# Kernel tuning notes

Hardware: AMD Instinct MI355X
Metric: run time of the kernel (lower is better)

The kernel has to match this reference:

```python
"""Hybrid decoder trunk: DEPTH layers of one pre-RMSNorm mixer sub-layer with two parallel
causal token-mixer branches (chunkwise multi-scale retention, differential attention with
ALiBi and QK-norm), each widened with a SiLU gate path, projected to D_MODEL, merged by
per-channel sigmoid gates computed from the normalised input, then one output projection.

Inputs:
  x               (BATCH, SEQ, D_MODEL)          residual stream
  norm_g          (DEPTH, D_MODEL)               pre-RMSNorm gains
  w_in            (DEPTH, D_MODEL, N_IN)         single combined input projection
  ret_norm_g      (DEPTH, RET_V)                 retention per-head output norm gains
  ret_w_o         (DEPTH, RET_V, D_MODEL)        retention branch -> D_MODEL
  diff_q_norm_g   (DEPTH, DIFF_DK)               QK-norm gain for queries
  diff_k_norm_g   (DEPTH, DIFF_DK)               QK-norm gain for keys
  diff_lq1/lk1/lq2/lk2 (DEPTH, DIFF_DK)          lambda re-parameterisation vectors
  diff_sub_norm_g (DEPTH, DIFF_V)                differential attention per-head output norm gains
  diff_w_o        (DEPTH, DIFF_V, D_MODEL)       diff-attention branch -> D_MODEL
  w_out           (DEPTH, D_MODEL, D_MODEL)      single output projection
Output: (BATCH, SEQ, D_MODEL)
"""
import math
import jax, jax.numpy as jnp
from jax import lax
import numpy as np

D_MODEL = 1024
BATCH = 4
SEQ = 4096
DEPTH = 2

RET_HEADS = 8
RET_DK = 64
RET_DV = 128
RET_CHUNK = 128
DIFF_HEADS = 8
DIFF_DK = 64
DIFF_DV = 2 * DIFF_DK
Q_BLOCK = 128
EPS = 1e-6

RET_QK = RET_HEADS * RET_DK
RET_V = RET_HEADS * RET_DV
DIFF_QK = DIFF_HEADS * 2 * DIFF_DK
DIFF_V = DIFF_HEADS * DIFF_DV
IN_SPLITS = (RET_QK, RET_QK, RET_V, RET_V, DIFF_QK, DIFF_QK, DIFF_V, DIFF_V, D_MODEL, D_MODEL)
N_IN = 2 * RET_QK + 2 * RET_V + 2 * DIFF_QK + 2 * DIFF_V + 2 * D_MODEL


def rms_norm(x, g):
    xf = x.astype(jnp.float32)
    xf = xf * lax.rsqrt(jnp.mean(xf * xf, axis=-1, keepdims=True) + EPS)
    return xf * g.astype(jnp.float32)


def retention(q, k, v):
    """Chunkwise-recurrent multi-scale retention. q,k: (B,S,H,dk), v: (B,S,H,dv)."""
    B, S, H, dk = q.shape
    dv = v.shape[-1]
    C = RET_CHUNK
    n = S // C
    log_gamma = jnp.log1p(-jnp.exp2(-5.0 - jnp.arange(H, dtype=jnp.float32)))
    pos = jnp.arange(C, dtype=jnp.float32)
    rel = pos[:, None] - pos[None, :]
    inner_decay = jnp.where(rel >= 0, jnp.exp(jnp.maximum(rel, 0.0)[None] * log_gamma[:, None, None]), 0.0)
    q_decay = jnp.exp((pos + 1.0)[None] * log_gamma[:, None])
    k_decay = jnp.exp((C - 1.0 - pos)[None] * log_gamma[:, None])
    chunk_decay = jnp.exp(C * log_gamma)

    def to_chunks(t):
        return t.astype(jnp.float32).reshape(B, n, C, H, t.shape[-1]).transpose(1, 0, 3, 2, 4)

    qc = to_chunks(q)
    kc = to_chunks(k) * (dk ** -0.5)
    vc = to_chunks(v)

    def step(state, inp):
        qi, ki, vi = inp
        scores = jnp.einsum('bhnd,bhmd->bhnm', qi, ki) * inner_decay
        out = (jnp.einsum('bhnm,bhme->bhne', scores, vi)
               + jnp.einsum('bhnd,bhde->bhne', qi, state) * q_decay[..., None])
        state = (state * chunk_decay[:, None, None]
                 + jnp.einsum('bhmd,bhme->bhde', ki * k_decay[..., None], vi))
        return state, out

    state0 = jnp.zeros((B, H, dk, dv), jnp.float32)
    _, out = lax.scan(step, state0, (qc, kc, vc))
    return out.transpose(1, 0, 3, 2, 4).reshape(B, S, H, dv)


def diff_attention(q, k, v, lam):
    """Causal differential attention with ALiBi. q,k: (B,S,H,2,dk), v: (B,S,H,dv)."""
    B, S, H, _, dk = q.shape
    slopes = jnp.exp2(-8.0 * jnp.arange(1, H + 1, dtype=jnp.float32) / H)
    q = q.astype(jnp.float32) * (dk ** -0.5)
    k = k.astype(jnp.float32)
    v = v.astype(jnp.float32)
    outs = []
    for i in range(S // Q_BLOCK):
        start, end = i * Q_BLOCK, (i + 1) * Q_BLOCK
        qb = q[:, start:end]
        kb = k[:, :end]
        vb = v[:, :end]
        dist = (jnp.arange(start, end)[:, None] - jnp.arange(end)[None, :]).astype(jnp.float32)
        s = jnp.einsum('bqhjd,bkhjd->bhjqk', qb, kb) - slopes[None, :, None, None, None] * dist
        s = jnp.where(dist >= 0, s, -jnp.inf)
        p = jax.nn.softmax(s, axis=-1)
        a = p[:, :, 0] - lam * p[:, :, 1]
        outs.append(jnp.einsum('bhqk,bkhe->bqhe', a, vb))
    return jnp.concatenate(outs, axis=1)


def setup_inputs(seed: int = 0) -> dict:
    key = jax.random.key(seed)
    ks = jax.random.split(key, 15)
    f32 = jnp.float32
    n = lambda k, s: jax.random.normal(k, s, f32)
    return {
        "x": n(ks[0], (BATCH, SEQ, D_MODEL)),
        "norm_g": 1.0 + 0.02 * n(ks[1], (DEPTH, D_MODEL)),
        "w_in": n(ks[2], (DEPTH, D_MODEL, N_IN)) * D_MODEL ** -0.5,
        "ret_norm_g": 1.0 + 0.02 * n(ks[3], (DEPTH, RET_V)),
        "ret_w_o": n(ks[4], (DEPTH, RET_V, D_MODEL)) * RET_V ** -0.5,
        "diff_q_norm_g": 1.0 + 0.02 * n(ks[5], (DEPTH, DIFF_DK)),
        "diff_k_norm_g": 1.0 + 0.02 * n(ks[6], (DEPTH, DIFF_DK)),
        "diff_lq1": 0.1 * n(ks[7], (DEPTH, DIFF_DK)),
        "diff_lk1": 0.1 * n(ks[8], (DEPTH, DIFF_DK)),
        "diff_lq2": 0.1 * n(ks[9], (DEPTH, DIFF_DK)),
        "diff_lk2": 0.1 * n(ks[10], (DEPTH, DIFF_DK)),
        "diff_sub_norm_g": 1.0 + 0.02 * n(ks[11], (DEPTH, DIFF_V)),
        "diff_w_o": n(ks[12], (DEPTH, DIFF_V, D_MODEL)) * DIFF_V ** -0.5,
        "w_out": n(ks[13], (DEPTH, D_MODEL, D_MODEL)) * D_MODEL ** -0.5,
    }


def reference(x, norm_g, w_in, ret_norm_g, ret_w_o, diff_q_norm_g, diff_k_norm_g,
              diff_lq1, diff_lk1, diff_lq2, diff_lk2, diff_sub_norm_g, diff_w_o, w_out):
    B, S, _ = x.shape
    split_idx = [int(v) for v in np.cumsum(IN_SPLITS)[:-1]]
    for l in range(DEPTH):
        h = rms_norm(x, norm_g[l]).astype(x.dtype)
        z = jnp.einsum('bsd,dn->bsn', h, w_in[l])
        (q_r, k_r, v_r, gate_r, q_d, k_d, v_d, gate_d,
         mg_r, mg_d) = jnp.split(z, split_idx, axis=-1)

        o_r = retention(q_r.reshape(B, S, RET_HEADS, RET_DK),
                        k_r.reshape(B, S, RET_HEADS, RET_DK),
                        v_r.reshape(B, S, RET_HEADS, RET_DV))
        o_r = rms_norm(o_r, ret_norm_g[l].reshape(RET_HEADS, RET_DV)).reshape(B, S, RET_V)
        o_r = (o_r * jax.nn.silu(gate_r.astype(jnp.float32))).astype(x.dtype)
        y_r = jnp.einsum('bse,ed->bsd', o_r, ret_w_o[l])

        lam_init = 0.8 - 0.6 * math.exp(-0.3 * l)
        lam = (jnp.exp(jnp.sum(diff_lq1[l].astype(jnp.float32) * diff_lk1[l].astype(jnp.float32)))
               - jnp.exp(jnp.sum(diff_lq2[l].astype(jnp.float32) * diff_lk2[l].astype(jnp.float32)))
               + lam_init)
        qd = rms_norm(q_d.reshape(B, S, DIFF_HEADS, 2, DIFF_DK), diff_q_norm_g[l])
        kd = rms_norm(k_d.reshape(B, S, DIFF_HEADS, 2, DIFF_DK), diff_k_norm_g[l])
        o_d = diff_attention(qd, kd, v_d.reshape(B, S, DIFF_HEADS, DIFF_DV), lam)
        o_d = rms_norm(o_d, diff_sub_norm_g[l].reshape(DIFF_HEADS, DIFF_DV)) * (1.0 - lam_init)
        o_d = (o_d.reshape(B, S, DIFF_V) * jax.nn.silu(gate_d.astype(jnp.float32))).astype(x.dtype)
        y_d = jnp.einsum('bse,ed->bsd', o_d, diff_w_o[l])

        m = jax.nn.sigmoid(mg_r) * y_r + jax.nn.sigmoid(mg_d) * y_d
        x = (x + jnp.einsum('bsd,de->bse', m, w_out[l])).astype(x.dtype)
    return x
```

## Files before the change

kernel.hip:

```cpp
#include <hip/hip_runtime.h>
#include <cstdio>
#include <cstdint>
#include <cstddef>

constexpr int DM = 1024, BATCH = 4, SEQ = 4096, DEPTH = 2, T = BATCH * SEQ, NIN = 9216;
constexpr float EPS = 1e-6f;
constexpr float LOG2E = 1.4426950408889634f;

typedef unsigned short bf16;
typedef short bf16x8 __attribute__((ext_vector_type(8)));
typedef float f32x4 __attribute__((ext_vector_type(4)));
typedef unsigned u32x4 __attribute__((ext_vector_type(4)));
#define LAS __attribute__((address_space(3)))
#define GAS __attribute__((address_space(1)))

__device__ __forceinline__ float bf2f(bf16 v) { return __uint_as_float(((unsigned)v) << 16); }
__device__ __forceinline__ unsigned f2bf_u(float f) { unsigned u = __float_as_uint(f); return (u + 0x7fffu + ((u >> 16) & 1u)) >> 16; }
__device__ __forceinline__ bf16 f2bf(float f) { return (bf16)f2bf_u(f); }
__device__ __forceinline__ unsigned pk2(float lo, float hi) { return f2bf_u(lo) | (f2bf_u(hi) << 16); }
typedef float f32x2_t __attribute__((ext_vector_type(2))); typedef __bf16 bf16x2_t __attribute__((ext_vector_type(2)));
__device__ __forceinline__ unsigned cvt_pk_bf16(float lo, float hi) { f32x2_t v = {lo, hi}; bf16x2_t b = __builtin_convertvector(v, bf16x2_t); return __builtin_bit_cast(unsigned, b); }
__device__ __forceinline__ float fast_sigmoid(float v) { return __builtin_amdgcn_rcpf(1.0f + __builtin_amdgcn_exp2f(-v * LOG2E)); }
__device__ __forceinline__ float lo_bf(unsigned w) { return __uint_as_float(w << 16); }
__device__ __forceinline__ float hi_bf(unsigned w) { return __uint_as_float(w & 0xffff0000u); }

constexpr size_t MiB = 1u << 20;
constexpr size_t WS_CTL = 0, CTL_ZERO_BYTES = 64 * 1024;
constexpr size_t WS_WIN = 1 * MiB, WS_WRO = 19 * MiB, WS_WDO = 21 * MiB, WS_WOUT = 23 * MiB;
constexpr size_t WS_H = 25 * MiB, WS_QR = 57 * MiB, WS_KR = 73 * MiB, WS_VR = 89 * MiB, WS_SGR = 121 * MiB, WS_QD = 153 * MiB, WS_KD = 185 * MiB,
                 WS_VD = 217 * MiB, WS_SGD = 249 * MiB;
constexpr size_t WS_W1 = 281 * MiB;
constexpr size_t WS_END = 287 * MiB;
constexpr size_t WS_MBUF = 57 * MiB;
constexpr size_t WS_MBF = WS_VD;
constexpr size_t WS_SMGR = WS_QD, WS_SMGD = WS_KD;
constexpr int CW_BAR = 4096;

namespace pg8 {
constexpr int BM = 256, BK = 64, HALF = 128, HTB = HALF * BK * 2, STAGE_BYTES = 8 * HTB, NXCD = 8, WGM = 8;
__host__ __device__ __forceinline__ int lds_byte(int r, int c) { const int st = (r >> 4) * 2 + (c >> 5), rr = r & 15, cc = c & 31, ob = rr * 64 + cc * 2; return st * 1024 + (ob ^ (((ob >> 9) & 1) << 5)); }
__host__ __device__ __forceinline__ void stage_rc(int b, int& R, int& C) { const int st = b / 1024, sb = b % 1024, swz = sb ^ (((sb >> 9) & 1) << 5); R = (st >> 1) * 16 + swz / 64; C = (st & 1) * 32 + (swz % 64) / 2; }
__host__ __device__ __forceinline__ int perm32(int rho) { const int n = rho >> 4, i = rho & 15; return 8 * (i >> 2) + 4 * n + (i & 3); }

struct Unit { int pm, pn, kind; const char* a; const char* b; };

__device__ __forceinline__ void tile_of(int L, int nM, int nN, int& pm, int& pn) {
    const int nwg = nM * nN; int wgid = L;
    { const int q = nwg / NXCD, r = nwg % NXCD, xcd = wgid % NXCD, off = wgid / NXCD; wgid = (xcd < r ? xcd * (q + 1) : r * (q + 1) + (xcd - r) * q) + off; }
    const int nig = WGM * nN, gid = wgid / nig, fm = gid * WGM, gsz = (nM - fm) < WGM ? (nM - fm) : WGM;
    pm = fm + ((wgid % nig) % gsz); pn = (wgid % nig) / gsz;
}

template <class Epi, class Sched, bool ALIGN_EPI, bool SP2>
// ... 225 lines not shown
                    for (int bj = 0; bj < 2; ++bj) { pre[m][bj][0] = *(const f32x4*)(xin + ro + 32 * bj); pre[m][bj][1] = *(const f32x4*)(xin + ro + 32 * bj + 4); } }
#pragma unroll
                for (int m = 0; m < 4; ++m) { const size_t ro = (size_t)(row0 + ai * 128 + m * 16) * 1024 + cb;
#pragma unroll
                    for (int bj = 0; bj < 2; ++bj) { *(f32x4*)(xout + ro + 32 * bj) = pre[m][bj][0] + acc[ai][bj][m][0]; *(f32x4*)(xout + ro + 32 * bj + 4) = pre[m][bj][1] + acc[ai][bj][m][1]; } }
                asm volatile("" ::: "memory");
            }
        }
    }
};

struct SchedG1A {
    const char* A; const char* B; int G, c;
    __device__ __forceinline__ bool next(int i, pg8::Unit& u) const {
        const int L = i * G + c; if (L >= 64 * 28) return false;
        int pm, pg; pg8::tile_of(L, 64, 28, pm, pg);
        u.pm = pm; u.a = A + (size_t)pm * TSTEP; u.b = B + (size_t)pg * TSTEP;
        if (pg < 2) { u.kind = K_QR; u.pn = pg; } else if (pg < 4) { u.kind = K_KR; u.pn = pg - 2; } else if (pg < 8) { u.kind = K_VR; u.pn = pg - 4; } else if (pg < 12) { u.kind = K_SGR; u.pn = pg - 8; }
        else if (pg < 16) { u.kind = K_QD; u.pn = pg - 12; } else if (pg < 20) { u.kind = K_KD; u.pn = pg - 16; } else if (pg < 24) { u.kind = K_VD; u.pn = pg - 20; } else { u.kind = K_SGD; u.pn = pg - 24; }
        return true;
    }
};
struct SchedP34 {
    const char *ws, *Wro; int c;
    __device__ __forceinline__ bool next(int i, pg8::Unit& u) const {
        if (i >= 4) return false;
        const char* H = ws + WS_H; const char* OR = ws + WS_SGR; const char* OD = ws + WS_SGD; const char* Win = ws + WS_WIN; const char* Wdo = Wro + 2 * MiB;
        int pm, pn; pg8::tile_of(c, 64, 4, pm, pn); u.pm = pm; u.pn = pn;
        if (i == 0) { u.kind = K_MGR; u.a = H + (size_t)pm * TSTEP; u.b = Win + (size_t)(28 + pn) * TSTEP; }
        else if (i == 1) { u.kind = K_MGD; u.a = H + (size_t)pm * TSTEP; u.b = Win + (size_t)(32 + pn) * TSTEP; }
        else if (i == 2) { u.kind = K_YR; u.a = OR + (size_t)pm * TSTEP; u.b = Wro + (size_t)pn * TSTEP; }
        else { u.kind = K_YD; u.a = OD + (size_t)pm * TSTEP; u.b = Wdo + (size_t)pn * TSTEP; }
        return true;
    }
};
struct SchedG4 {
    const char *Mb, *Wout; int c;
    __device__ __forceinline__ bool next(int i, pg8::Unit& u) const {
        if (i >= 1) return false;
        int pm, pn; pg8::tile_of(c, 64, 4, pm, pn); u.pm = pm; u.pn = pn; u.kind = K_OUT; u.a = Mb + (size_t)pm * TSTEP; u.b = Wout + (size_t)pn * TSTEP; return true;
    }
};


namespace att {
typedef float f32x16 __attribute__((ext_vector_type(16)));
typedef short s16x4 __attribute__((ext_vector_type(4)));
typedef short v4i16_t __attribute__((ext_vector_type(4)));
constexpr int SLOT_OFF = 65536, SLOT_BYTES = 32768, V_OFF = 16384;
__device__ __forceinline__ int crow(int r, int hi) { return (r & 3) + 8 * (r >> 2) + 4 * hi; }
// ... 50 lines not shown
                const bf16x8 kfa = *(LAS const bf16x8*)(slot + koff + (2 * d0) * 1024), kfb = *(LAS const bf16x8*)(slot + koff + (8 + 2 * d0) * 1024);
                const bf16x8 qfa = *(LAS const bf16x8*)(lds + qoff + d0 * 1024), qfb = *(LAS const bf16x8*)(lds + qoff + (4 + d0) * 1024);
                pA = ATT_MFMA(kfa, qfa, pA); pB = ATT_MFMA(kfb, qfb, pB);
            }
            bf16x8 vf[4][2];
#pragma unroll
            for (int eb = 0; eb < 4; ++eb)
#pragma unroll
                for (int ks = 0; ks < 2; ++ks) { const s16x4 vlo = vtr(slot + voff + eb * 4096 + ks * 1024), vhi = vtr(slot + voff + eb * 4096 + ks * 1024 + 512);
                    vf[eb][ks] = (bf16x8){vlo[0], vlo[1], vlo[2], vlo[3], vhi[0], vhi[1], vhi[2], vhi[3]}; }
            u32x4 pwA[2], pwB[2];
            { float s = 0.f;
#pragma unroll
              for (int r = 0; r < 16; ++r) { pA[r] = __builtin_amdgcn_exp2f(pA[r]); s += pA[r]; }
              lsum[0] += s;
#pragma unroll
              for (int i = 0; i < 4; ++i) { pwA[0][i] = cvt_pk_bf16(pA[2 * i], pA[2 * i + 1]); pwA[1][i] = cvt_pk_bf16(pA[8 + 2 * i], pA[9 + 2 * i]); } }
            { float s = 0.f;
#pragma unroll
              for (int r = 0; r < 16; ++r) { pB[r] = __builtin_amdgcn_exp2f(pB[r]); s += pB[r]; }
              lsum[1] += s;
#pragma unroll
              for (int i = 0; i < 4; ++i) { pwB[0][i] = cvt_pk_bf16(pB[2 * i], pB[2 * i + 1]); pwB[1][i] = cvt_pk_bf16(pB[8 + 2 * i], pB[9 + 2 * i]); } }
#pragma unroll
            for (int eb = 0; eb < 4; ++eb)
#pragma unroll
                for (int ks = 0; ks < 2; ++ks) {
                    O[0][eb] = ATT_MFMA(vf[eb][ks], __builtin_bit_cast(bf16x8, pwA[ks]), O[0][eb]);
                    O[1][eb] = ATT_MFMA(vf[eb][ks], __builtin_bit_cast(bf16x8, pwB[ks]), O[1][eb]);
                }
        }
        __syncthreads();
    }
    lsum[0] += __shfl_xor(lsum[0], 32); lsum[1] += __shfl_xor(lsum[1], 32);
    LAS float* dump = (LAS float*)(lds + rg * 32768);
    LAS float* lx = (LAS float*)(lds + 131072 + rg * 1024);
    if (kg == 1) {
#pragma unroll
        for (int j = 0; j < 2; ++j)
#pragma unroll
            for (int eb = 0; eb < 4; ++eb)
#pragma unroll
                for (int r = 0; r < 16; ++r) dump[((j * 4 + eb) * 16 + r) * 64 + lane] = O[j][eb][r];
        lx[lane] = lsum[0]; lx[64 + lane] = lsum[1];
    }
    asm volatile("s_waitcnt lgkmcnt(0)" ::: "memory");
    __syncthreads();
    if (kg == 0) {
#pragma unroll
        for (int j = 0; j < 2; ++j)
#pragma unroll
            for (int eb = 0; eb < 4; ++eb)
                {
// ... 145 lines not shown
#pragma unroll
            for (int g = 0; g < 4; ++g) *(LAS unsigned long long*)(lds + OST + (32 * ib + r32) * 256 + (64 * eh + 32 * eb + 8 * g + 4 * hi) * 2) =
                (unsigned long long)cvt_pk_bf16(O[eb][4 * g], O[eb][4 * g + 1]) | ((unsigned long long)cvt_pk_bf16(O[eb][4 * g + 2], O[eb][4 * g + 3]) << 32);
        asm volatile("s_waitcnt lgkmcnt(0)" ::: "memory"); __builtin_amdgcn_s_barrier(); asm volatile("" ::: "memory");
#pragma unroll
        for (int g = 0; g < 4; ++g) { unsigned long long v = (unsigned long long)cvt_pk_bf16(sblk[4 * g], sblk[4 * g + 1]) | ((unsigned long long)cvt_pk_bf16(sblk[4 * g + 2], sblk[4 * g + 3]) << 32);
            *(LAS unsigned long long*)(lds + ST + (32 * ebo + r32) * 128 + (32 * dh + 8 * g + 4 * hi) * 2) = v; }
#pragma unroll
        for (int k = 0; k < 4; ++k) { const int row = prow + 32 * k; const LAS float* rp = (const LAS float*)(lds + RED) + row * 2;
            const float rs = __builtin_amdgcn_rsqf((rp[0] + rp[1]) * (1.0f / 128.0f) + EPS);
            const u32x4 ov = *(LAS const u32x4*)(lds + OST + row * 256 + pcol * 2); const u32x4 gg = gt[k];
            u32x4 res;
            res.x = cvt_pk_bf16(lo_bf(ov.x) * rs * gA[0] * lo_bf(gg.x), hi_bf(ov.x) * rs * gA[1] * hi_bf(gg.x));
            res.y = cvt_pk_bf16(lo_bf(ov.y) * rs * gA[2] * lo_bf(gg.y), hi_bf(ov.y) * rs * gA[3] * hi_bf(gg.y));
            res.z = cvt_pk_bf16(lo_bf(ov.z) * rs * gB[0] * lo_bf(gg.z), hi_bf(ov.z) * rs * gB[1] * hi_bf(gg.z));
            res.w = cvt_pk_bf16(lo_bf(ov.w) * rs * gB[2] * lo_bf(gg.w), hi_bf(ov.w) * rs * gB[3] * hi_bf(gg.w));
            *(u32x4*)(SGR + (t0 + row) * 1024 + h * 128 + pcol) = res; }
    }
    __syncthreads();
#undef RET_STAGE
}
}

__device__ const unsigned short att_order[1024] = {223, 255, 479, 511, 735, 767, 991, 1023, 222, 254, 478, 510, 734, 766, 990, 1022, 221, 253, 477, 509, 733, 765, 989, 1021, 220, 252, 476, 508, 732, 764, 988, 1020, 219, 251, 475, 507, 731, 763, 987, 1019, 218, 250, 474, 506, 730, 762, 986, 1018, 217, 249, 473, 505, 729, 761, 985, 1017, 216, 248, 472, 504, 728, 760, 984, 1016, 215, 247, 471, 503, 727, 759, 983, 1015, 214, 246, 470, 502, 726, 758, 982, 1014, 213, 245, 469, 501, 725, 757, 981, 1013, 212, 244, 468, 500, 724, 756, 980, 1012, 179, 180, 181, 182, 183, 184, 185, 186, 187, 188, 189, 190, 191, 211, 243, 435, 436, 437, 438, 439, 440, 441, 442, 443, 444, 445, 446, 447, 467, 499, 691, 692, 693, 694, 695, 696, 697, 698, 699, 700, 701, 702, 703, 723, 755, 947, 948, 949, 950, 951, 952, 953, 954, 955, 956, 957, 958, 959, 979, 1011, 178, 210, 242, 434, 466, 498, 690, 722, 754, 946, 978, 1010, 177, 209, 241, 433, 465, 497, 689, 721, 753, 945, 977, 1009, 176, 208, 240, 432, 464, 496, 688, 720, 752, 944, 976, 1008, 175, 207, 239, 431, 463, 495, 687, 719, 751, 943, 975, 1007, 174, 206, 238, 430, 462, 494, 686, 718, 750, 942, 974, 1006, 173, 205, 237, 429, 461, 493, 685, 717, 749, 941, 973, 1005, 172, 204, 236, 428, 460, 492, 684, 716, 748, 940, 972, 1004, 171, 203, 235, 427, 459, 491, 683, 715, 747, 939, 971, 1003, 170, 202, 234, 426, 458, 490, 682, 714, 746, 938, 970, 1002, 138, 139, 140, 141, 142, 143, 144, 145, 146, 147, 148, 149, 150, 151, 152, 153, 154, 155, 156, 157, 158, 159, 394, 395, 396, 397, 398, 399, 400, 401, 402, 403, 404, 405, 406, 407, 408, 409, 410, 411, 412, 413, 414, 415, 650, 651, 652, 653, 654, 655, 656, 657, 658, 659, 660, 661, 662, 663, 664, 665, 666, 667, 668, 669, 670, 671, 906, 907, 908, 909, 910, 911, 912, 913, 914, 915, 916, 917, 918, 919, 920, 921, 922, 923, 924, 925, 926, 927, 137, 169, 201, 233, 393, 425, 457, 489, 649, 681, 713, 745, 905, 937, 969, 1001, 136, 168, 200, 232, 392, 424, 456, 488, 648, 680, 712, 744, 904, 936, 968, 1000, 135, 167, 199, 231, 391, 423, 455, 487, 647, 679, 711, 743, 903, 935, 967, 999, 134, 166, 198, 230, 390, 422, 454, 486, 646, 678, 710, 742, 902, 934, 966, 998, 101, 102, 103, 104, 105, 106, 107, 108, 109, 110, 111, 112, 113, 114, 115, 116, 117, 118, 119, 120, 121, 122, 123, 124, 125, 126, 127, 133, 165, 197, 229, 357, 358, 359, 360, 361, 362, 363, 364, 365, 366, 367, 368, 369, 370, 371, 372, 373, 374, 375, 376, 377, 378, 379, 380, 381, 382, 383, 389, 421, 453, 485, 613, 614, 615, 616, 617, 618, 619, 620, 621, 622, 623, 624, 625, 626, 627, 628, 629, 630, 631, 632, 633, 634, 635, 636, 637, 638, 639, 645, 677, 709, 741, 869, 870, 871, 872, 873, 874, 875, 876, 877, 878, 879, 880, 881, 882, 883, 884, 885, 886, 887, 888, 889, 890, 891, 892, 893, 894, 895, 901, 933, 965, 997, 100, 132, 164, 196, 228, 356, 388, 420, 452, 484, 612, 644, 676, 708, 740, 868, 900, 932, 964, 996, 99, 131, 163, 195, 227, 355, 387, 419, 451, 483, 611, 643, 675, 707, 739, 867, 899, 931, 963, 995, 67, 68, 69, 70, 71, 72, 73, 74, 75, 76, 77, 78, 79, 80, 81, 82, 83, 84, 85, 86, 87, 88, 89, 90, 91, 92, 93, 94, 95, 323, 324, 325, 326, 327, 328, 329, 330, 331, 332, 333, 334, 335, 336, 337, 338, 339, 340, 341, 342, 343, 344, 345, 346, 347, 348, 349, 350, 351, 579, 580, 581, 582, 583, 584, 585, 586, 587, 588, 589, 590, 591, 592, 593, 594, 595, 596, 597, 598, 599, 600, 601, 602, 603, 604, 605, 606, 607, 835, 836, 837, 838, 839, 840, 841, 842, 843, 844, 845, 846, 847, 848, 849, 850, 851, 852, 853, 854, 855, 856, 857, 858, 859, 860, 861, 862, 863, 66, 98, 130, 162, 194, 226, 322, 354, 386, 418, 450, 482, 578, 610, 642, 674, 706, 738, 834, 866, 898, 930, 962, 994, 34, 35, 36, 37, 38, 39, 40, 41, 42, 43, 44, 45, 46, 47, 48, 49, 50, 51, 52, 53, 54, 55, 56, 57, 58, 59, 60, 61, 62, 63, 290, 291, 292, 293, 294, 295, 296, 297, 298, 299, 300, 301, 302, 303, 304, 305, 306, 307, 308, 309, 310, 311, 312, 313, 314, 315, 316, 317, 318, 319, 546, 547, 548, 549, 550, 551, 552, 553, 554, 555, 556, 557, 558, 559, 560, 561, 562, 563, 564, 565, 566, 567, 568, 569, 570, 571, 572, 573, 574, 575, 802, 803, 804, 805, 806, 807, 808, 809, 810, 811, 812, 813, 814, 815, 816, 817, 818, 819, 820, 821, 822, 823, 824, 825, 826, 827, 828, 829, 830, 831, 1, 2, 3, 4, 5, 6, 7, 8, 9, 10, 11, 12, 13, 14, 15, 16, 17, 18, 19, 20, 21, 22, 23, 24, 25, 26, 27, 28, 29, 30, 31, 33, 65, 97, 129, 161, 193, 225, 257, 258, 259, 260, 261, 262, 263, 264, 265, 266, 267, 268, 269, 270, 271, 272, 273, 274, 275, 276, 277, 278, 279, 280, 281, 282, 283, 284, 285, 286, 287, 289, 321, 353, 385, 417, 449, 481, 513, 514, 515, 516, 517, 518, 519, 520, 521, 522, 523, 524, 525, 526, 527, 528, 529, 530, 531, 532, 533, 534, 535, 536, 537, 538, 539, 540, 541, 542, 543, 545, 577, 609, 641, 673, 705, 737, 769, 770, 771, 772, 773, 774, 775, 776, 777, 778, 779, 780, 781, 782, 783, 784, 785, 786, 787, 788, 789, 790, 791, 792, 793, 794, 795, 796, 797, 798, 799, 801, 833, 865, 897, 929, 961, 993, 0, 32, 64, 96, 128, 160, 192, 224, 256, 288, 320, 352, 384, 416, 448, 480, 512, 544, 576, 608, 640, 672, 704, 736, 768, 800, 832, 864, 896, 928, 960, 992};
constexpr int CW_QUEUE = 2048;

#define XB_TMO      128
#define XB_XCNT(j)  (256  + 64 * (j))
#define XB_XSUB(j)  (1280 + 64 * (j))
#define XB_XGEN(j)  (2304 + 64 * (j))
#define XB_TOP      3328
#define XB_TOPGEN   3392
#define XCD_BAR_WORDS 3456
#define XB_SPIN_CAP (1u << 18)
__device__ __forceinline__ unsigned xb_ld(unsigned* p)              { return __hip_atomic_load(p, __ATOMIC_RELAXED, __HIP_MEMORY_SCOPE_AGENT); }
__device__ __forceinline__ unsigned xb_add(unsigned* p, unsigned v) { return __hip_atomic_fetch_add(p, v, __ATOMIC_RELAXED, __HIP_MEMORY_SCOPE_AGENT); }
__device__ __forceinline__ unsigned xb_xcc_id() { return (unsigned)__builtin_amdgcn_s_getreg((3 << 11) | 20) & 0xFu; }
#define XB_SPIN(cond, bar) do { unsigned _sp = 0; while (cond) { __builtin_amdgcn_s_sleep(1); \
    if ((++_sp & 255u) == 0u) { if (xb_ld(&(bar)[XB_TMO])) break; if (_sp > XB_SPIN_CAP) { atomicAdd(&(bar)[XB_TMO], 1u); break; } } } } while (0)
struct XcdBarrier { unsigned* bar; unsigned x; volatile LAS unsigned* st; };
__device__ __forceinline__ XcdBarrier xcd_barrier_post(unsigned* bar, volatile LAS unsigned* st) {
    XcdBarrier b; b.bar = bar; b.x = xb_xcc_id(); b.st = st;
    if (threadIdx.x == 0) (void)xb_add(&bar[XB_XCNT(b.x)], 1u);
    return b;
}
__device__ __forceinline__ void xcd_barrier_complete(unsigned* bar, unsigned x, unsigned& nloc, unsigned& nx) {
    const unsigned G = gridDim.x * gridDim.y * gridDim.z;
// ... 23 lines not shown
            asm volatile("s_waitcnt vmcnt(0)" ::: "memory");
            const unsigned og = xb_add(&bar[XB_TOP], 1u);
            const unsigned tg = og / nx;
            if (og + 1u == (tg + 1u) * nx) xb_add(&bar[XB_TOPGEN], 1u);
            else XB_SPIN(xb_ld(&bar[XB_TOPGEN]) == tg, bar);
            __builtin_amdgcn_fence(__ATOMIC_ACQUIRE, "agent");
            xb_add(&bar[XB_XGEN(b.x)], 1u);
            asm volatile("s_waitcnt vmcnt(0)" ::: "memory");
        } else {
            XB_SPIN(xb_ld(&bar[XB_XGEN(b.x)]) == gen, bar);
            __builtin_amdgcn_fence(__ATOMIC_ACQUIRE, "agent");
            asm volatile("s_waitcnt vmcnt(0)" ::: "memory");
        }
    }
    __syncthreads();
}

#define LDS_WAIT() asm volatile("s_waitcnt lgkmcnt(0)" ::: "memory")
__device__ __forceinline__ float wave_sum(float v) {
#pragma unroll
    for (int o = 1; o < 64; o <<= 1) v += __shfl_xor(v, o);
    return v;
}
__device__ __forceinline__ void p0_transpose_item(const float* W, int K, int N, bf16* WT, LAS float* scr, int item, int lane) {
    const int nblk = N / 32, kb = item / nblk, nb = item % nblk, k0 = 64 * kb, n0 = 32 * nb;
#pragma unroll 8
    for (int i = 0; i < 32; ++i) { const int kk = 2 * i + (lane >> 5); scr[kk * 33 + (lane & 31)] = W[(size_t)(k0 + kk) * N + n0 + (lane & 31)]; }
    LDS_WAIT(); asm volatile("" ::: "memory");
    const int c = lane & 7;
#pragma unroll
    for (int j = 0; j < 4; ++j) { const int n = (lane >> 3) + 8 * j; const LAS float* s = scr + (8 * c) * 33 + n;
        u32x4 o; o.x = pk2(s[0 * 33], s[1 * 33]); o.y = pk2(s[2 * 33], s[3 * 33]); o.z = pk2(s[4 * 33], s[5 * 33]); o.w = pk2(s[6 * 33], s[7 * 33]);
        *(GAS u32x4*)(WT + (size_t)(n0 + n) * K + k0 + 8 * c) = o; }
    LDS_WAIT(); asm volatile("" ::: "memory");
}
__device__ __forceinline__ void rms_row_to_bf16(const float* xrow, const float* g, bf16* orow, int lane) {
    const GAS f32x4* xr = (const GAS f32x4*)xrow + lane; const GAS f32x4* gr = (const GAS f32x4*)g + lane;
    f32x4 v[4]; float s = 0.f;
#pragma unroll
    for (int j = 0; j < 4; ++j) { v[j] = xr[64 * j]; s += (v[j].x * v[j].x + v[j].y * v[j].y) + (v[j].z * v[j].z + v[j].w * v[j].w); }
    const float rs = 1.0f / sqrtf(wave_sum(s) * (1.f / DM) + EPS);
    GAS unsigned long long* o8 = (GAS unsigned long long*)orow + lane;
#pragma unroll
    for (int j = 0; j < 4; ++j) { const f32x4 gg = gr[64 * j];
        o8[64 * j] = (unsigned long long)pk2(v[j].x * rs * gg.x, v[j].y * rs * gg.y) | ((unsigned long long)pk2(v[j].z * rs * gg.z, v[j].w * rs * gg.w) << 32); }
}

__device__ __forceinline__ const float* in_ptr(int k) {
    typedef __attribute__((address_space(4))) const char* cptr4;
    cptr4 ka = (cptr4)__builtin_amdgcn_kernarg_segment_ptr(); cptr4 kb;
    asm volatile("s_mov_b64 %0, %1" : "=s"(kb) : "s"(ka));
    typedef const float* cfp; typedef __attribute__((address_space(4))) const cfp* cfp4;
    return *(cfp4)(kb + k * 8);
}
constexpr int NWAVES = 8;
constexpr int RING_BYTES = 131072, LDS_BYTES = 163840, LDSCTL_OFF = LDS_BYTES - 1024, MISC_OFF = LDSCTL_OFF + 320;
struct Args { const float* in[14]; float* out; unsigned char* ws; int ph_lo, ph_hi, li, pad; };
constexpr int N_PHASES = 10;

__global__ void __launch_bounds__(NWAVES * 64, 2) mk_fwd(Args args) {
    extern __shared__ __attribute__((aligned(16))) unsigned char lds_raw[];
    LAS unsigned char* lds = (LAS unsigned char*)lds_raw;
    volatile LAS unsigned* MISC = (volatile LAS unsigned*)(lds + MISC_OFF);
    const int tid = threadIdx.x, lane_k = tid & 63, wave = __builtin_amdgcn_readfirstlane(tid >> 6);
    const int G = gridDim.x, bx = blockIdx.x; const int vcu = (G % 8 == 0) ? (bx % 8) * (G / 8) + bx / 8 : bx;
    unsigned char* const ws_k = (unsigned char*)in_ptr(15);
    unsigned* ctl = (unsigned*)(ws_k + WS_CTL);
    for (int u = tid; u < (LDS_BYTES - LDSCTL_OFF) / 4; u += NWAVES * 64) ((LAS unsigned*)(lds + LDSCTL_OFF))[u] = 0u;
    __syncthreads();
    const int lo = args.ph_lo, hi = args.ph_hi;
    XcdBarrier bar; bar.bar = ctl + CW_BAR + args.li * XCD_BAR_WORDS; bar.x = 0; bar.st = nullptr;
    if (hi - lo > 1) bar = xcd_barrier_post(ctl + CW_BAR + args.li * XCD_BAR_WORDS, MISC + 8);
#define IN(k) (lo <= (k) && (k) < hi)
#define SEAM(k) do { if (IN(k) && IN((k) + 1)) xcd_barrier(bar); } while (0)

    if (IN(0)) {
        unsigned char* const ws = ws_k; int lane = lane_k; asm volatile("" : "+v"(lane));
        bf16* Wt_in = (bf16*)(ws + WS_WIN); bf16* H = (bf16*)(ws + WS_H);
        LAS float* scr = (LAS float*)(lds + wave * 16384);
        const int gw = vcu * NWAVES + wave, NGW = G * NWAVES;
        constexpr int I_IN = (DM / 64) * (NIN / 32), I_SQ = (DM / 64) * (DM / 32);
        for (int it = gw; it < I_IN + 6 * I_SQ; it += NGW) {
            int r = it;
            if (r < I_IN) { p0_transpose_item(in_ptr(2), DM, NIN, Wt_in, scr, r, lane); continue; } r -= I_IN;
            const int which = r / I_SQ, item = r % I_SQ, l = which / 3, w = which % 3;
            const float* src = (w == 0 ? in_ptr(4) : w == 1 ? in_ptr(12) : in_ptr(13)) + (size_t)l * DM * DM;
            bf16* dst = (bf16*)(ws + (l == 0 ? WS_WRO : WS_W1) + (size_t)w * 2 * MiB);
            p0_transpose_item(src, DM, DM, dst, scr, item, lane);
        }
        const float* x0 = in_ptr(0); const float* g0 = in_ptr(1);
        for (int m = gw; m < T; m += NGW) rms_row_to_bf16(x0 + (size_t)m * DM, g0, H + (size_t)m * DM, lane);
        LDS_WAIT(); __syncthreads();
    }
    SEAM(0);

#pragma unroll 1
    for (int l = 0; l < DEPTH; ++l) {
        const int pb = 1 + 5 * l;
        if (IN(pb)) {
            unsigned char* const ws = ws_k;
            Epi<0> E; E.ws = ws; E.xin = nullptr; E.xout = nullptr; E.gq = in_ptr(5) + l * 64; E.gk = in_ptr(6) + l * 64;
            SchedG1A S{(const char*)(ws + WS_H), (const char*)(ws + WS_WIN), G, bx};
            pg8::gemm_phase<Epi<0>, SchedG1A, true, true>(lds, DM, S, E);
        }
        SEAM(pb);
        if (IN(pb + 1)) {
            unsigned char* const ws = ws_k;
            float s1 = 0.f, s2 = 0.f; { const float* q1 = in_ptr(7) + l * 64; const float* k1 = in_ptr(8) + l * 64; const float* q2 = in_ptr(9) + l * 64; const float* k2 = in_ptr(10) + l * 64;
                for (int i = 0; i < 64; ++i) { s1 += q1[i] * k1[i]; s2 += q2[i] * k2[i]; } }
            const float lam_init = 0.8f - 0.6f * __expf(-0.3f * (float)l), lam = __expf(s1) - __expf(s2) + lam_init;
            const float* gsub = in_ptr(11) + l * 1024;
            float gqm = 0.f, gkm = 0.f; { const float* gq = in_ptr(5) + l * 64; const float* gk = in_ptr(6) + l * 64; for (int i = 0; i < 64; ++i) { gqm = fmaxf(gqm, fabsf(gq[i])); gkm = fmaxf(gkm, fabsf(gk[i])); } }
            const float Bnd = 1.02f * 8.0f * LOG2E * gqm * gkm;
            const float* gret = in_ptr(3) + l * 1024;
            unsigned* qhead = ctl + CW_QUEUE + 64 * l;
            for (;;) {
                if (tid == 0) MISC[16] = __hip_atomic_fetch_add(qhead, 1u, __ATOMIC_RELAXED, __HIP_MEMORY_SCOPE_AGENT);
                __syncthreads();
                const int item = (int)MISC[16];
                __syncthreads();
                if (item >= 128 + 1024) break;
                if (item < 128) { const int qt = 3 - (item >> 5), bh2 = item & 31; ret::ret_unit(lds, ws, bh2 >> 3, bh2 & 7, gret, 8 * qt, 8 * qt + 8); }
                else { const int u = att_order[item - 128], bh = u >> 5, hh = bh & 7;
                    const float wf = (2.0f * Bnd + 28.0f) / (__builtin_amdgcn_exp2f(-(float)(hh + 1)) * LOG2E);
                    att::attn_unit(lds, ws, bh >> 3, hh, u & 31, lam, 1.0f - lam_init, gsub, wf < 8192.f ? (int)wf + 1 : 8192); }
            }
        }
        SEAM(pb + 1);
        if (IN(pb + 2)) {
            unsigned char* const ws = ws_k;
            Epi<1> E; E.ws = ws; E.xin = nullptr; E.xout = nullptr; E.gq = nullptr; E.gk = nullptr;
            SchedP34 S{(const char*)ws, (const char*)(ws + (l == 0 ? WS_WRO : WS_W1)), bx};
            pg8::gemm_phase<Epi<1>, SchedP34, true, true>(lds, DM, S, E);
        }
        SEAM(pb + 2);
        if (IN(pb + 3)) {
            unsigned char* const ws = ws_k;
            Epi<2> E; E.ws = ws; E.xin = (l == 0) ? in_ptr(0) : (const float*)in_ptr(14); E.xout = (float*)in_ptr(14); E.gq = nullptr; E.gk = nullptr;
            SchedG4 S{(const char*)(ws + WS_MBF), (const char*)(ws + (l == 0 ? WS_WRO : WS_W1) + 4 * MiB), bx};
            pg8::gemm_phase<Epi<2>, SchedG4, false, true>(lds, DM, S, E);
        }
        SEAM(pb + 3);
        if (l == 0) {
            if (IN(5)) {
                unsigned char* const ws = ws_k; int lane = lane_k; asm volatile("" : "+v"(lane));
                bf16* Wt_in = (bf16*)(ws + WS_WIN); bf16* H = (bf16*)(ws + WS_H);
                LAS float* scr = (LAS float*)(lds + wave * 16384);
                const int gw = vcu * NWAVES + wave, NGW = G * NWAVES;
                constexpr int I_IN = (DM / 64) * (NIN / 32);
                const float* w1 = in_ptr(2) + (size_t)DM * NIN;
                for (int it = gw; it < I_IN; it += NGW) p0_transpose_item(w1, DM, NIN, Wt_in, scr, it, lane);
                const float* x1 = in_ptr(14); const float* g1 = in_ptr(1) + DM;
                for (int m = gw; m < T; m += NGW) rms_row_to_bf16(x1 + (size_t)m * DM, g1, H + (size_t)m * DM, lane);
                LDS_WAIT(); __syncthreads();
            }
            SEAM(5);
        }
    }
#undef IN
#undef SEAM
}

extern "C" void kernel_launch(void* const* d_in, const int* in_sizes, int n_in, void* d_out, int out_size, void* d_ws, size_t ws_size, hipStream_t stream) {
    static int ready = 0;
    if (ready == 0) {
        if (n_in != 14 || ws_size < WS_END || out_size != T * DM) { fprintf(stderr, "kernel_launch: unexpected problem (n_in %d, ws %zu, out %d)\n", n_in, ws_size, out_size); ready = -1; return; }
        if (hipFuncSetAttribute((const void*)mk_fwd, hipFuncAttributeMaxDynamicSharedMemorySize, LDS_BYTES) != hipSuccess) { fprintf(stderr, "kernel_launch: hipFuncSetAttribute failed\n"); ready = -1; return; }
        ready = 1;
    }
    if (ready < 0) return;
    (void)hipMemsetAsync((char*)d_ws + WS_CTL, 0, CTL_ZERO_BYTES, stream);
    Args a{};
    for (int i = 0; i < 14; ++i) a.in[i] = (const float*)d_in[i];
    a.out = (float*)d_out; a.ws = (unsigned char*)d_ws;
    a.ph_lo = 0; a.ph_hi = N_PHASES; a.li = 0;
    hipLaunchKernelGGL(mk_fwd, dim3(256), dim3(NWAVES * 64), LDS_BYTES, stream, a);
}
// ... 1 lines not shown
```

Measured before the change: 1.294 ms.

## Transpose both layers' input weights upfront, widen transpose tiles, per-XCD mixer queues

Moves the layer-1 input-weight transpose out of the mid-trunk phase into the initial prologue. The layer-0 transposed weights now go to the H region, and the layer-0 normalised activations are written into the output buffer. The transpose uses 64x64 tiles with vectorised float4 loads, and RMSNorm processes four rows per wave iteration. The single global work queue for the retention/attention mixer is replaced by eight per-XCD lists with work stealing, and the attention PV MFMA block is wrapped in s_setprio. These aim to shorten the serial prologue and phase-5 work and to improve mixer load balance and locality, at the cost of buffer aliasing that must stay correct and more complex scheduling.

```diff
diff --git a/kernel.hip b/kernel.hip
--- a/kernel.hip
+++ b/kernel.hip
@@ -29,6 +29,7 @@
 constexpr size_t WS_WIN = 1 * MiB, WS_WRO = 19 * MiB, WS_WDO = 21 * MiB, WS_WOUT = 23 * MiB;
 constexpr size_t WS_H = 25 * MiB, WS_QR = 57 * MiB, WS_KR = 73 * MiB, WS_VR = 89 * MiB, WS_SGR = 121 * MiB, WS_QD = 153 * MiB, WS_KD = 185 * MiB,
                  WS_VD = 217 * MiB, WS_SGD = 249 * MiB;
+constexpr size_t WS_WIN0 = WS_H;
 constexpr size_t WS_W1 = 281 * MiB;
 constexpr size_t WS_END = 287 * MiB;
 constexpr size_t WS_MBUF = 57 * MiB;
@@ -300,10 +301,10 @@
     }
 };
 struct SchedP34 {
-    const char *ws, *Wro; int c;
+    const char *ws, *Wro, *H, *Win; int c;
     __device__ __forceinline__ bool next(int i, pg8::Unit& u) const {
         if (i >= 4) return false;
-        const char* H = ws + WS_H; const char* OR = ws + WS_SGR; const char* OD = ws + WS_SGD; const char* Win = ws + WS_WIN; const char* Wdo = Wro + 2 * MiB;
+        const char* OR = ws + WS_SGR; const char* OD = ws + WS_SGD; const char* Wdo = Wro + 2 * MiB;
         int pm, pn; pg8::tile_of(c, 64, 4, pm, pn); u.pm = pm; u.pn = pn;
         if (i == 0) { u.kind = K_MGR; u.a = H + (size_t)pm * TSTEP; u.b = Win + (size_t)(28 + pn) * TSTEP; }
         else if (i == 1) { u.kind = K_MGD; u.a = H + (size_t)pm * TSTEP; u.b = Win + (size_t)(32 + pn) * TSTEP; }
@@ -400,6 +401,7 @@
               lsum[1] += s;
 #pragma unroll
               for (int i = 0; i < 4; ++i) { pwB[0][i] = cvt_pk_bf16(pB[2 * i], pB[2 * i + 1]); pwB[1][i] = cvt_pk_bf16(pB[8 + 2 * i], pB[9 + 2 * i]); } }
+            __builtin_amdgcn_s_setprio(1);
 #pragma unroll
             for (int eb = 0; eb < 4; ++eb)
 #pragma unroll
@@ -407,6 +409,7 @@
                     O[0][eb] = ATT_MFMA(vf[eb][ks], __builtin_bit_cast(bf16x8, pwA[ks]), O[0][eb]);
                     O[1][eb] = ATT_MFMA(vf[eb][ks], __builtin_bit_cast(bf16x8, pwB[ks]), O[1][eb]);
                 }
+            __builtin_amdgcn_s_setprio(0);
         }
         __syncthreads();
     }
@@ -598,7 +601,7 @@
 }
 }
 
-__device__ const unsigned short att_order[1024] = {223, 255, 479, 511, 735, 767, 991, 1023, 222, 254, 478, 510, 734, 766, 990, 1022, 221, 253, 477, 509, 733, 765, 989, 1021, 220, 252, 476, 508, 732, 764, 988, 1020, 219, 251, 475, 507, 731, 763, 987, 1019, 218, 250, 474, 506, 730, 762, 986, 1018, 217, 249, 473, 505, 729, 761, 985, 1017, 216, 248, 472, 504, 728, 760, 984, 1016, 215, 247, 471, 503, 727, 759, 983, 1015, 214, 246, 470, 502, 726, 758, 982, 1014, 213, 245, 469, 501, 725, 757, 981, 1013, 212, 244, 468, 500, 724, 756, 980, 1012, 179, 180, 181, 182, 183, 184, 185, 186, 187, 188, 189, 190, 191, 211, 243, 435, 436, 437, 438, 439, 440, 441, 442, 443, 444, 445, 446, 447, 467, 499, 691, 692, 693, 694, 695, 696, 697, 698, 699, 700, 701, 702, 703, 723, 755, 947, 948, 949, 950, 951, 952, 953, 954, 955, 956, 957, 958, 959, 979, 1011, 178, 210, 242, 434, 466, 498, 690, 722, 754, 946, 978, 1010, 177, 209, 241, 433, 465, 497, 689, 721, 753, 945, 977, 1009, 176, 208, 240, 432, 464, 496, 688, 720, 752, 944, 976, 1008, 175, 207, 239, 431, 463, 495, 687, 719, 751, 943, 975, 1007, 174, 206, 238, 430, 462, 494, 686, 718, 750, 942, 974, 1006, 173, 205, 237, 429, 461, 493, 685, 717, 749, 941, 973, 1005, 172, 204, 236, 428, 460, 492, 684, 716, 748, 940, 972, 1004, 171, 203, 235, 427, 459, 491, 683, 715, 747, 939, 971, 1003, 170, 202, 234, 426, 458, 490, 682, 714, 746, 938, 970, 1002, 138, 139, 140, 141, 142, 143, 144, 145, 146, 147, 148, 149, 150, 151, 152, 153, 154, 155, 156, 157, 158, 159, 394, 395, 396, 397, 398, 399, 400, 401, 402, 403, 404, 405, 406, 407, 408, 409, 410, 411, 412, 413, 414, 415, 650, 651, 652, 653, 654, 655, 656, 657, 658, 659, 660, 661, 662, 663, 664, 665, 666, 667, 668, 669, 670, 671, 906, 907, 908, 909, 910, 911, 912, 913, 914, 915, 916, 917, 918, 919, 920, 921, 922, 923, 924, 925, 926, 927, 137, 169, 201, 233, 393, 425, 457, 489, 649, 681, 713, 745, 905, 937, 969, 1001, 136, 168, 200, 232, 392, 424, 456, 488, 648, 680, 712, 744, 904, 936, 968, 1000, 135, 167, 199, 231, 391, 423, 455, 487, 647, 679, 711, 743, 903, 935, 967, 999, 134, 166, 198, 230, 390, 422, 454, 486, 646, 678, 710, 742, 902, 934, 966, 998, 101, 102, 103, 104, 105, 106, 107, 108, 109, 110, 111, 112, 113, 114, 115, 116, 117, 118, 119, 120, 121, 122, 123, 124, 125, 126, 127, 133, 165, 197, 229, 357, 358, 359, 360, 361, 362, 363, 364, 365, 366, 367, 368, 369, 370, 371, 372, 373, 374, 375, 376, 377, 378, 379, 380, 381, 382, 383, 389, 421, 453, 485, 613, 614, 615, 616, 617, 618, 619, 620, 621, 622, 623, 624, 625, 626, 627, 628, 629, 630, 631, 632, 633, 634, 635, 636, 637, 638, 639, 645, 677, 709, 741, 869, 870, 871, 872, 873, 874, 875, 876, 877, 878, 879, 880, 881, 882, 883, 884, 885, 886, 887, 888, 889, 890, 891, 892, 893, 894, 895, 901, 933, 965, 997, 100, 132, 164, 196, 228, 356, 388, 420, 452, 484, 612, 644, 676, 708, 740, 868, 900, 932, 964, 996, 99, 131, 163, 195, 227, 355, 387, 419, 451, 483, 611, 643, 675, 707, 739, 867, 899, 931, 963, 995, 67, 68, 69, 70, 71, 72, 73, 74, 75, 76, 77, 78, 79, 80, 81, 82, 83, 84, 85, 86, 87, 88, 89, 90, 91, 92, 93, 94, 95, 323, 324, 325, 326, 327, 328, 329, 330, 331, 332, 333, 334, 335, 336, 337, 338, 339, 340, 341, 342, 343, 344, 345, 346, 347, 348, 349, 350, 351, 579, 580, 581, 582, 583, 584, 585, 586, 587, 588, 589, 590, 591, 592, 593, 594, 595, 596, 597, 598, 599, 600, 601, 602, 603, 604, 605, 606, 607, 835, 836, 837, 838, 839, 840, 841, 842, 843, 844, 845, 846, 847, 848, 849, 850, 851, 852, 853, 854, 855, 856, 857, 858, 859, 860, 861, 862, 863, 66, 98, 130, 162, 194, 226, 322, 354, 386, 418, 450, 482, 578, 610, 642, 674, 706, 738, 834, 866, 898, 930, 962, 994, 34, 35, 36, 37, 38, 39, 40, 41, 42, 43, 44, 45, 46, 47, 48, 49, 50, 51, 52, 53, 54, 55, 56, 57, 58, 59, 60, 61, 62, 63, 290, 291, 292, 293, 294, 295, 296, 297, 298, 299, 300, 301, 302, 303, 304, 305, 306, 307, 308, 309, 310, 311, 312, 313, 314, 315, 316, 317, 318, 319, 546, 547, 548, 549, 550, 551, 552, 553, 554, 555, 556, 557, 558, 559, 560, 561, 562, 563, 564, 565, 566, 567, 568, 569, 570, 571, 572, 573, 574, 575, 802, 803, 804, 805, 806, 807, 808, 809, 810, 811, 812, 813, 814, 815, 816, 817, 818, 819, 820, 821, 822, 823, 824, 825, 826, 827, 828, 829, 830, 831, 1, 2, 3, 4, 5, 6, 7, 8, 9, 10, 11, 12, 13, 14, 15, 16, 17, 18, 19, 20, 21, 22, 23, 24, 25, 26, 27, 28, 29, 30, 31, 33, 65, 97, 129, 161, 193, 225, 257, 258, 259, 260, 261, 262, 263, 264, 265, 266, 267, 268, 269, 270, 271, 272, 273, 274, 275, 276, 277, 278, 279, 280, 281, 282, 283, 284, 285, 286, 287, 289, 321, 353, 385, 417, 449, 481, 513, 514, 515, 516, 517, 518, 519, 520, 521, 522, 523, 524, 525, 526, 527, 528, 529, 530, 531, 532, 533, 534, 535, 536, 537, 538, 539, 540, 541, 542, 543, 545, 577, 609, 641, 673, 705, 737, 769, 770, 771, 772, 773, 774, 775, 776, 777, 778, 779, 780, 781, 782, 783, 784, 785, 786, 787, 788, 789, 790, 791, 792, 793, 794, 795, 796, 797, 798, 799, 801, 833, 865, 897, 929, 961, 993, 0, 32, 64, 96, 128, 160, 192, 224, 256, 288, 320, 352, 384, 416, 448, 480, 512, 544, 576, 608, 640, 672, 704, 736, 768, 800, 832, 864, 896, 928, 960, 992};
+constexpr int MIX_LIST_ITEMS = 16 + 4 * 32;
 constexpr int CW_QUEUE = 2048;
 
 #define XB_TMO      128
@@ -668,28 +671,43 @@
     for (int o = 1; o < 64; o <<= 1) v += __shfl_xor(v, o);
     return v;
 }
+constexpr int P0_SCR_BYTES = 64 * 65 * 4;
 __device__ __forceinline__ void p0_transpose_item(const float* W, int K, int N, bf16* WT, LAS float* scr, int item, int lane) {
-    const int nblk = N / 32, kb = item / nblk, nb = item % nblk, k0 = 64 * kb, n0 = 32 * nb;
-#pragma unroll 8
-    for (int i = 0; i < 32; ++i) { const int kk = 2 * i + (lane >> 5); scr[kk * 33 + (lane & 31)] = W[(size_t)(k0 + kk) * N + n0 + (lane & 31)]; }
+    const int nblk = N / 64, kb = item / nblk, nb = item % nblk, k0 = 64 * kb, n0 = 64 * nb;
+    const int lr = lane >> 4, lc = (lane & 15) * 4;
+    const GAS f32x4* src = (const GAS f32x4*)(W + (size_t)(k0 + lr) * N + n0 + lc);
+    f32x4 v[16];
+#pragma unroll
+    for (int i = 0; i < 16; ++i) v[i] = src[(size_t)i * N];
+#pragma unroll
+    for (int i = 0; i < 16; ++i) { LAS float* d = scr + (4 * i + lr) * 65 + lc; d[0] = v[i].x; d[1] = v[i].y; d[2] = v[i].z; d[3] = v[i].w; }
     LDS_WAIT(); asm volatile("" ::: "memory");
     const int c = lane & 7;
 #pragma unroll
-    for (int j = 0; j < 4; ++j) { const int n = (lane >> 3) + 8 * j; const LAS float* s = scr + (8 * c) * 33 + n;
-        u32x4 o; o.x = pk2(s[0 * 33], s[1 * 33]); o.y = pk2(s[2 * 33], s[3 * 33]); o.z = pk2(s[4 * 33], s[5 * 33]); o.w = pk2(s[6 * 33], s[7 * 33]);
+    for (int j = 0; j < 8; ++j) { const int n = (lane >> 3) + 8 * j; const LAS float* q = scr + (8 * c) * 65 + n;
+        u32x4 o; o.x = pk2(q[0 * 65], q[1 * 65]); o.y = pk2(q[2 * 65], q[3 * 65]); o.z = pk2(q[4 * 65], q[5 * 65]); o.w = pk2(q[6 * 65], q[7 * 65]);
         *(GAS u32x4*)(WT + (size_t)(n0 + n) * K + k0 + 8 * c) = o; }
     LDS_WAIT(); asm volatile("" ::: "memory");
 }
-__device__ __forceinline__ void rms_row_to_bf16(const float* xrow, const float* g, bf16* orow, int lane) {
+__device__ __forceinline__ void rms_rows4_to_bf16(const float* xrow, const float* g, bf16* orow, int lane) {
     const GAS f32x4* xr = (const GAS f32x4*)xrow + lane; const GAS f32x4* gr = (const GAS f32x4*)g + lane;
-    f32x4 v[4]; float s = 0.f;
-#pragma unroll
-    for (int j = 0; j < 4; ++j) { v[j] = xr[64 * j]; s += (v[j].x * v[j].x + v[j].y * v[j].y) + (v[j].z * v[j].z + v[j].w * v[j].w); }
-    const float rs = 1.0f / sqrtf(wave_sum(s) * (1.f / DM) + EPS);
+    f32x4 v[4][4];
+#pragma unroll
+    for (int r = 0; r < 4; ++r)
+#pragma unroll
+        for (int j = 0; j < 4; ++j) v[r][j] = xr[256 * r + 64 * j];
+    f32x4 gg[4];
+#pragma unroll
+    for (int j = 0; j < 4; ++j) gg[j] = gr[64 * j];
     GAS unsigned long long* o8 = (GAS unsigned long long*)orow + lane;
 #pragma unroll
-    for (int j = 0; j < 4; ++j) { const f32x4 gg = gr[64 * j];
-        o8[64 * j] = (unsigned long long)pk2(v[j].x * rs * gg.x, v[j].y * rs * gg.y) | ((unsigned long long)pk2(v[j].z * rs * gg.z, v[j].w * rs * gg.w) << 32); }
+    for (int r = 0; r < 4; ++r) { float s = 0.f;
+#pragma unroll
+        for (int j = 0; j < 4; ++j) s += (v[r][j].x * v[r][j].x + v[r][j].y * v[r][j].y) + (v[r][j].z * v[r][j].z + v[r][j].w * v[r][j].w);
+        const float rs = 1.0f / sqrtf(wave_sum(s) * (1.f / DM) + EPS);
+#pragma unroll
+        for (int j = 0; j < 4; ++j)
+            o8[256 * r + 64 * j] = (unsigned long long)pk2(v[r][j].x * rs * gg[j].x, v[r][j].y * rs * gg[j].y) | ((unsigned long long)pk2(v[r][j].z * rs * gg[j].z, v[r][j].w * rs * gg[j].w) << 32); }
 }
 
 __device__ __forceinline__ const float* in_ptr(int k) {
@@ -722,20 +740,19 @@
 
     if (IN(0)) {
         unsigned char* const ws = ws_k; int lane = lane_k; asm volatile("" : "+v"(lane));
-        bf16* Wt_in = (bf16*)(ws + WS_WIN); bf16* H = (bf16*)(ws + WS_H);
-        LAS float* scr = (LAS float*)(lds + wave * 16384);
+        LAS float* scr = (LAS float*)(lds + wave * P0_SCR_BYTES);
         const int gw = vcu * NWAVES + wave, NGW = G * NWAVES;
-        constexpr int I_IN = (DM / 64) * (NIN / 32), I_SQ = (DM / 64) * (DM / 32);
-        for (int it = gw; it < I_IN + 6 * I_SQ; it += NGW) {
+        constexpr int I_IN = (DM / 64) * (NIN / 64), I_SQ = (DM / 64) * (DM / 64);
+        for (int it = gw; it < 2 * I_IN + 6 * I_SQ; it += NGW) {
             int r = it;
-            if (r < I_IN) { p0_transpose_item(in_ptr(2), DM, NIN, Wt_in, scr, r, lane); continue; } r -= I_IN;
+            if (r < 2 * I_IN) { const int l = r / I_IN; p0_transpose_item(in_ptr(2) + (size_t)l * DM * NIN, DM, NIN, (bf16*)(ws + (l == 0 ? WS_WIN0 : WS_WIN)), scr, r % I_IN, lane); continue; } r -= 2 * I_IN;
             const int which = r / I_SQ, item = r % I_SQ, l = which / 3, w = which % 3;
             const float* src = (w == 0 ? in_ptr(4) : w == 1 ? in_ptr(12) : in_ptr(13)) + (size_t)l * DM * DM;
             bf16* dst = (bf16*)(ws + (l == 0 ? WS_WRO : WS_W1) + (size_t)w * 2 * MiB);
             p0_transpose_item(src, DM, DM, dst, scr, item, lane);
         }
-        const float* x0 = in_ptr(0); const float* g0 = in_ptr(1);
-        for (int m = gw; m < T; m += NGW) rms_row_to_bf16(x0 + (size_t)m * DM, g0, H + (size_t)m * DM, lane);
+        const float* x0 = in_ptr(0); const float* g0 = in_ptr(1); bf16* H = (bf16*)in_ptr(14);
+        for (int m = 4 * gw; m < T; m += 4 * NGW) rms_rows4_to_bf16(x0 + (size_t)m * DM, g0, H + (size_t)m * DM, lane);
         LDS_WAIT(); __syncthreads();
     }
     SEAM(0);
@@ -746,7 +763,7 @@
         if (IN(pb)) {
             unsigned char* const ws = ws_k;
             Epi<0> E; E.ws = ws; E.xin = nullptr; E.xout = nullptr; E.gq = in_ptr(5) + l * 64; E.gk = in_ptr(6) + l * 64;
-            SchedG1A S{(const char*)(ws + WS_H), (const char*)(ws + WS_WIN), G, bx};
+            SchedG1A S{l == 0 ? (const char*)in_ptr(14) : (const char*)(ws + WS_H), (const char*)(ws + (l == 0 ? WS_WIN0 : WS_WIN)), G, bx};
             pg8::gemm_phase<Epi<0>, SchedG1A, true, true>(lds, DM, S, E);
         }
         SEAM(pb);
@@ -759,24 +776,30 @@
             float gqm = 0.f, gkm = 0.f; { const float* gq = in_ptr(5) + l * 64; const float* gk = in_ptr(6) + l * 64; for (int i = 0; i < 64; ++i) { gqm = fmaxf(gqm, fabsf(gq[i])); gkm = fmaxf(gkm, fabsf(gk[i])); } }
             const float Bnd = 1.02f * 8.0f * LOG2E * gqm * gkm;
             const float* gret = in_ptr(3) + l * 1024;
-            unsigned* qhead = ctl + CW_QUEUE + 64 * l;
+            unsigned* qbase = ctl + CW_QUEUE + 512 * l;
+            int lst = (int)(xb_xcc_id() & 7u), tried = 0;
             for (;;) {
-                if (tid == 0) MISC[16] = __hip_atomic_fetch_add(qhead, 1u, __ATOMIC_RELAXED, __HIP_MEMORY_SCOPE_AGENT);
+                if (tid == 0) {
+                    unsigned it = 0xffffffffu;
+                    while (tried < 8) { it = __hip_atomic_fetch_add(qbase + 32 * lst, 1u, __ATOMIC_RELAXED, __HIP_MEMORY_SCOPE_AGENT); if (it < (unsigned)MIX_LIST_ITEMS) break; it = 0xffffffffu; lst = (lst + 1) & 7; ++tried; }
+                    MISC[16] = it; MISC[17] = (unsigned)lst;
+                }
                 __syncthreads();
-                const int item = (int)MISC[16];
+                const unsigned item = MISC[16]; const int li_ = (int)MISC[17];
                 __syncthreads();
-                if (item >= 128 + 1024) break;
-                if (item < 128) { const int qt = 3 - (item >> 5), bh2 = item & 31; ret::ret_unit(lds, ws, bh2 >> 3, bh2 & 7, gret, 8 * qt, 8 * qt + 8); }
-                else { const int u = att_order[item - 128], bh = u >> 5, hh = bh & 7;
+                if (item == 0xffffffffu) break;
+                const int bb = li_ >> 1; const unsigned htab = (li_ & 1) ? 0x0156u : 0x2347u;
+                if (item < 16u) { const int hh = (int)((htab >> (4 * (item & 3u))) & 7u), qt = 3 - (int)(item >> 2); ret::ret_unit(lds, ws, bb, hh, gret, 8 * qt, 8 * qt + 8); }
+                else { const unsigned a_ = item - 16u; const int hh = (int)((htab >> (4 * (a_ >> 5))) & 7u), qb = 31 - (int)(a_ & 31u);
                     const float wf = (2.0f * Bnd + 28.0f) / (__builtin_amdgcn_exp2f(-(float)(hh + 1)) * LOG2E);
-                    att::attn_unit(lds, ws, bh >> 3, hh, u & 31, lam, 1.0f - lam_init, gsub, wf < 8192.f ? (int)wf + 1 : 8192); }
+                    att::attn_unit(lds, ws, bb, hh, qb, lam, 1.0f - lam_init, gsub, wf < 8192.f ? (int)wf + 1 : 8192); }
             }
         }
         SEAM(pb + 1);
         if (IN(pb + 2)) {
             unsigned char* const ws = ws_k;
             Epi<1> E; E.ws = ws; E.xin = nullptr; E.xout = nullptr; E.gq = nullptr; E.gk = nullptr;
-            SchedP34 S{(const char*)ws, (const char*)(ws + (l == 0 ? WS_WRO : WS_W1)), bx};
+            SchedP34 S{(const char*)ws, (const char*)(ws + (l == 0 ? WS_WRO : WS_W1)), l == 0 ? (const char*)in_ptr(14) : (const char*)(ws + WS_H), (const char*)(ws + (l == 0 ? WS_WIN0 : WS_WIN)), bx};
             pg8::gemm_phase<Epi<1>, SchedP34, true, true>(lds, DM, S, E);
         }
         SEAM(pb + 2);
@@ -790,15 +813,11 @@
         if (l == 0) {
             if (IN(5)) {
                 unsigned char* const ws = ws_k; int lane = lane_k; asm volatile("" : "+v"(lane));
-                bf16* Wt_in = (bf16*)(ws + WS_WIN); bf16* H = (bf16*)(ws + WS_H);
-                LAS float* scr = (LAS float*)(lds + wave * 16384);
+                bf16* H = (bf16*)(ws + WS_H);
                 const int gw = vcu * NWAVES + wave, NGW = G * NWAVES;
-                constexpr int I_IN = (DM / 64) * (NIN / 32);
-                const float* w1 = in_ptr(2) + (size_t)DM * NIN;
-                for (int it = gw; it < I_IN; it += NGW) p0_transpose_item(w1, DM, NIN, Wt_in, scr, it, lane);
                 const float* x1 = in_ptr(14); const float* g1 = in_ptr(1) + DM;
-                for (int m = gw; m < T; m += NGW) rms_row_to_bf16(x1 + (size_t)m * DM, g1, H + (size_t)m * DM, lane);
-                LDS_WAIT(); __syncthreads();
+                for (int m = 4 * gw; m < T; m += 4 * NGW) rms_rows4_to_bf16(x1 + (size_t)m * DM, g1, H + (size_t)m * DM, lane);
+                __syncthreads();
             }
             SEAM(5);
         }
```

Result: no change. 1.311 ms (+1.3%).
